# Kernel optimization log

Measured on AMD Instinct MI355X. Metric: run time of the kernel, lower is better.

Reference implementation:

```python
import jax
import jax.numpy as jnp
from jax import lax


D_MODEL = 2048
BATCH = 1
SEQ = 8192
DEPTH = 4

ML_HEADS = 4
ML_DIM = D_MODEL // 16
ML_WIDTH = ML_HEADS * ML_DIM
ML_CONV = 3
FORGET_BIAS_LO = 3.0
FORGET_BIAS_HI = 6.0
NEG_INIT = -1e30
RET_HEADS = 4
RET_QK = D_MODEL // 32
RET_V = D_MODEL // 16
RET_WIDTH = RET_HEADS * RET_V
RET_DECAY_BASE = 5.0
MLA_HEADS = 8
MLA_NOPE = D_MODEL // 16
ROPE_DIM = D_MODEL // 32
MLA_V = D_MODEL // 16
MLA_Q_RANK = D_MODEL // 4
MLA_KV_RANK = D_MODEL // 8
MLA_WIDTH = MLA_HEADS * MLA_V
MIX_WIDTH = ML_WIDTH + RET_WIDTH + MLA_WIDTH
IN_SIZES = (ML_WIDTH, ML_WIDTH, ML_WIDTH, ML_WIDTH, 4 * ML_HEADS,
            RET_HEADS * RET_QK, RET_HEADS * RET_QK, RET_WIDTH, RET_WIDTH,
            MLA_Q_RANK, MLA_KV_RANK, ROPE_DIM)
IN_WIDTH = sum(IN_SIZES)
D_FF = 4 * D_MODEL
CHUNK = 128
Q_BLOCK = 128
ROPE_THETA = 10000.0
EPS = 1e-6


def _split_points():
    pts, acc = [], 0
    for s in IN_SIZES[:-1]:
        acc += s
        pts.append(acc)
    return pts


def _rms(x, g):
    xf = x.astype(jnp.float32)
    y = xf * lax.rsqrt(jnp.mean(xf * xf, axis=-1, keepdims=True) + EPS)
    return (y * g.astype(jnp.float32)).astype(x.dtype)


def _head_rms(h, g):
    B, S, H, d = h.shape
    hf = h.astype(jnp.float32)
    y = hf * lax.rsqrt(jnp.mean(hf * hf, axis=-1, keepdims=True) + EPS)
    return y.reshape(B, S, H * d) * g.astype(jnp.float32)


def _rope_tables(positions):
    half = ROPE_DIM // 2
    inv = ROPE_THETA ** (-jnp.arange(half, dtype=jnp.float32) / half)
    ang = positions.astype(jnp.float32)[..., None] * inv
    return jnp.cos(ang)[:, :, None, :], jnp.sin(ang)[:, :, None, :]


def _apply_rope(x, cos, sin):
    x1, x2 = jnp.split(x.astype(jnp.float32), 2, axis=-1)
    return jnp.concatenate([x1 * cos - x2 * sin, x2 * cos + x1 * sin], axis=-1).astype(x.dtype)


def _centred_conv(x, w):
    K = w.shape[0]
    pad = K // 2
    S = x.shape[1]
    xp = jnp.pad(x, ((0, 0), (pad, pad), (0, 0)))
    return sum(xp[:, j:j + S] * w[j] for j in range(K))


def _mlstm_chunkwise(q, k, v, log_i, log_f):
    B, H, S, d = q.shape
    nc = S // CHUNK
    qc = (q * d ** -0.5).reshape(B, H, nc, CHUNK, d)
    kc = k.reshape(B, H, nc, CHUNK, d)
    vc = v.reshape(B, H, nc, CHUNK, d)
    lic = log_i.reshape(B, H, nc, CHUNK)
    b = jnp.cumsum(log_f.reshape(B, H, nc, CHUNK), axis=-1)
    b_last = b[..., -1]
    w_end = b_last[..., None] - b + lic
    m_loc = jnp.max(w_end, axis=-1)
    e_end = jnp.exp(w_end - m_loc[..., None])
    c_loc = jnp.einsum('bhnld,bhnle,bhnl->bhnde', kc, vc, e_end)
    n_loc = jnp.einsum('bhnld,bhnl->bhnd', kc, e_end)

    def step(carry, inp):
        c, n, m = carry
        c_l, n_l, m_l, b_l = inp
        m_new = jnp.maximum(b_l + m, m_l)
        a = jnp.exp(b_l + m - m_new)
        g = jnp.exp(m_l - m_new)
        c_new = a[..., None, None] * c + g[..., None, None] * c_l
        n_new = a[..., None] * n + g[..., None] * n_l
        return (c_new, n_new, m_new), (c, n, m)

    init = (jnp.zeros((B, H, d, d), jnp.float32), jnp.zeros((B, H, d), jnp.float32),
            jnp.full((B, H), NEG_INIT, jnp.float32))
    xs = (jnp.moveaxis(c_loc, 2, 0), jnp.moveaxis(n_loc, 2, 0),
          jnp.moveaxis(m_loc, 2, 0), jnp.moveaxis(b_last, 2, 0))
    _, (c_st, n_st, m_st) = lax.scan(step, init, xs)
    c_st = jnp.moveaxis(c_st, 0, 2)
    n_st = jnp.moveaxis(n_st, 0, 2)
    m_st = jnp.moveaxis(m_st, 0, 2)

    mask = jnp.tril(jnp.ones((CHUNK, CHUNK), dtype=bool))
    d_log = jnp.where(mask, b[..., :, None] - b[..., None, :] + lic[..., None, :], -jnp.inf)
    inter_log = b + m_st[..., None]
    m_t = jnp.maximum(jnp.max(d_log, axis=-1), inter_log)
    w_intra = jnp.exp(d_log - m_t[..., None])
    w_inter = jnp.exp(inter_log - m_t)
    s = jnp.einsum('bhnld,bhnsd->bhnls', qc, kc) * w_intra
    num = (jnp.einsum('bhnls,bhnse->bhnle', s, vc)
           + w_inter[..., None] * jnp.einsum('bhnld,bhnde->bhnle', qc, c_st))
    den = jnp.sum(s, axis=-1) + w_inter * jnp.einsum('bhnld,bhnd->bhnl', qc, n_st)
    h = num / jnp.maximum(jnp.abs(den), jnp.exp(-m_t))[..., None]
    return h.reshape(B, H, S, d)


def _retention_chunkwise(q, k, v, log_gamma):
    B, H, S, dk = q.shape
    dv = v.shape[-1]
    nc = S // CHUNK
    qc = q.reshape(B, H, nc, CHUNK, dk)
    kc = k.reshape(B, H, nc, CHUNK, dk)
    vc = v.reshape(B, H, nc, CHUNK, dv)
    idx = jnp.arange(CHUNK, dtype=jnp.float32)
    diff = idx[:, None] - idx[None, :]
    lower = diff >= 0
    decay = jnp.where(lower[None], jnp.exp(jnp.where(lower, diff, 0.0)[None] * log_gamma[:, None, None]), 0.0)
    scores = jnp.einsum('bhnld,bhnsd->bhnls', qc, kc) * decay[None, :, None]
    y_intra = jnp.einsum('bhnls,bhnse->bhnle', scores, vc)
    zeta = jnp.exp((CHUNK - 1.0 - idx)[None, :] * log_gamma[:, None])
    r_loc = jnp.einsum('bhnld,bhnle,hl->bhnde', kc, vc, zeta)
    chunk_decay = jnp.exp(CHUNK * log_gamma)[None, :, None, None]

    def step(r, r_l):
        return chunk_decay * r + r_l, r

    _, r_start = lax.scan(step, jnp.zeros((B, H, dk, dv), jnp.float32), jnp.moveaxis(r_loc, 2, 0))
    r_start = jnp.moveaxis(r_start, 0, 2)
    inner = jnp.exp((idx + 1.0)[None, :] * log_gamma[:, None])
    y_inter = jnp.einsum('bhnld,bhnde->bhnle', qc, r_start) * inner[None, :, None, :, None]
    return (y_intra + y_inter).reshape(B, H, S, dv)


def _mlstm_group(q, k, v, o, gates, b_gates, w_conv, g_out):
    B, S, _ = q.shape
    qk = jax.nn.silu(_centred_conv(jnp.concatenate([q, k], axis=-1), w_conv))
    q, k = jnp.split(qk, 2, axis=-1)

    def to_heads(t):
        return t.astype(jnp.float32).reshape(B, S, ML_HEADS, ML_DIM).transpose(0, 2, 1, 3)

    qh, kh, vh = to_heads(q), to_heads(k), to_heads(v)
    gp = (gates + b_gates).astype(jnp.float32).reshape(B, S, 4, ML_HEADS).transpose(2, 0, 3, 1)
    i_fwd, f_fwd, i_bwd, f_bwd = gp[0], gp[1], gp[2], gp[3]

    def flip(t):
        return jnp.flip(t, axis=2)

    h_fwd = _mlstm_chunkwise(qh, kh, vh, i_fwd, jax.nn.log_sigmoid(f_fwd))
    h_bwd = flip(_mlstm_chunkwise(flip(qh), flip(kh), flip(vh), flip(i_bwd), jax.nn.log_sigmoid(flip(f_bwd))))
    h = (h_fwd + h_bwd).transpose(0, 2, 1, 3)
    return (jax.nn.sigmoid(o.astype(jnp.float32)) * _head_rms(h, g_out)).astype(v.dtype)


def _retention_group(q, k, v, g, cos, sin, g_out):
    B, S, _ = q.shape
    qh = _apply_rope(q.reshape(B, S, RET_HEADS, RET_QK), cos, sin).astype(jnp.float32).transpose(0, 2, 1, 3)
    kh = (_apply_rope(k.reshape(B, S, RET_HEADS, RET_QK), cos, sin).astype(jnp.float32)
          * RET_QK ** -0.5).transpose(0, 2, 1, 3)
    vh = v.astype(jnp.float32).reshape(B, S, RET_HEADS, RET_V).transpose(0, 2, 1, 3)
    log_gamma = jnp.log1p(-jnp.exp2(-RET_DECAY_BASE - jnp.arange(RET_HEADS, dtype=jnp.float32)))

    def flip(t):
        return jnp.flip(t, axis=2)

    y = (_retention_chunkwise(qh, kh, vh, log_gamma)
         + flip(_retention_chunkwise(flip(qh), flip(kh), flip(vh), log_gamma[::-1])))
    y = y.transpose(0, 2, 1, 3)
    return (jax.nn.silu(g.astype(jnp.float32)) * _head_rms(y, g_out)).astype(v.dtype)


def _mla_group(c_q, c_kv, k_rope, cos, sin, g_q_norm, w_q_up, g_kv_norm, w_kv_up):
    B, S, _ = c_q.shape
    q = (_rms(c_q, g_q_norm) @ w_q_up).reshape(B, S, MLA_HEADS, MLA_NOPE + ROPE_DIM)
    q = jnp.concatenate([q[..., :MLA_NOPE], _apply_rope(q[..., MLA_NOPE:], cos, sin)], axis=-1)
    kv = (_rms(c_kv, g_kv_norm) @ w_kv_up).reshape(B, S, MLA_HEADS, MLA_NOPE + MLA_V)
    k_nope, v = kv[..., :MLA_NOPE], kv[..., MLA_NOPE:]
    k_r = _apply_rope(k_rope[:, :, None, :], cos, sin)
    k = jnp.concatenate([k_nope, jnp.broadcast_to(k_r, (B, S, MLA_HEADS, ROPE_DIM))], axis=-1)
    scale = (MLA_NOPE + ROPE_DIM) ** -0.5
    nb = S // Q_BLOCK
    q_blocks = q.reshape(B, nb, Q_BLOCK, MLA_HEADS, MLA_NOPE + ROPE_DIM).transpose(1, 0, 2, 3, 4)

    def attend(qb):
        s = jnp.einsum('bqhd,bkhd->bhqk', qb, k).astype(jnp.float32) * scale
        p = jax.nn.softmax(s, axis=-1)
        return jnp.einsum('bhqk,bkhd->bqhd', p.astype(v.dtype), v)

    o = lax.map(attend, q_blocks)
    return o.transpose(1, 0, 2, 3, 4).reshape(B, S, MLA_WIDTH)


def _mixer(h, cos, sin, w_in, b_gates, w_conv, g_ml_out, g_ret_out, g_q_norm, w_q_up,
           g_kv_norm, w_kv_up, w_out):
    proj = h @ w_in
    (ml_q, ml_k, ml_v, ml_o, ml_gates, r_q, r_k, r_v, r_g,
     c_q, c_kv, k_rope) = jnp.split(proj, _split_points(), axis=-1)
    y_ml = _mlstm_group(ml_q, ml_k, ml_v, ml_o, ml_gates, b_gates, w_conv, g_ml_out)
    y_ret = _retention_group(r_q, r_k, r_v, r_g, cos, sin, g_ret_out)
    y_mla = _mla_group(c_q, c_kv, k_rope, cos, sin, g_q_norm, w_q_up, g_kv_norm, w_kv_up)
    y = jnp.concatenate([y_ml.astype(h.dtype), y_ret.astype(h.dtype), y_mla.astype(h.dtype)], axis=-1)
    return y @ w_out


def setup_inputs(seed: int = 0) -> dict:
    key = jax.random.key(seed)
    ks = jax.random.split(key, 20)

    def nrm(k, shape, scale):
        return jax.random.normal(k, shape, jnp.float32) * scale

    def gain(k, shape):
        return 1.0 + 0.02 * jax.random.normal(k, shape, jnp.float32)

    x = nrm(ks[0], (BATCH, SEQ, D_MODEL), 1.0)
    positions = (jax.random.randint(ks[1], (BATCH, 1), 0, 1024, dtype=jnp.int32)
                 + jnp.arange(SEQ, dtype=jnp.int32)[None, :]).astype(jnp.int32)
    forget = jnp.linspace(FORGET_BIAS_LO, FORGET_BIAS_HI, ML_HEADS, dtype=jnp.float32)
    zeros = jnp.zeros((ML_HEADS,), jnp.float32)
    b_gates = jnp.concatenate([zeros, forget, zeros, forget])[None, :] + nrm(ks[2], (DEPTH, 4 * ML_HEADS), 0.1)
    return {
        'x': x,
        'positions': positions,
        'g_mix': gain(ks[3], (DEPTH, D_MODEL)),
        'w_in': nrm(ks[4], (DEPTH, D_MODEL, IN_WIDTH), D_MODEL ** -0.5),
        'b_gates': b_gates,
        'w_conv': nrm(ks[5], (DEPTH, ML_CONV, 2 * ML_WIDTH), ML_CONV ** -0.5),
        'g_ml_out': gain(ks[6], (DEPTH, ML_WIDTH)),
        'g_ret_out': gain(ks[7], (DEPTH, RET_WIDTH)),
        'g_q_norm': gain(ks[8], (DEPTH, MLA_Q_RANK)),
        'w_q_up': nrm(ks[9], (DEPTH, MLA_Q_RANK, MLA_HEADS * (MLA_NOPE + ROPE_DIM)), MLA_Q_RANK ** -0.5),
        'g_kv_norm': gain(ks[10], (DEPTH, MLA_KV_RANK)),
        'w_kv_up': nrm(ks[11], (DEPTH, MLA_KV_RANK, MLA_HEADS * (MLA_NOPE + MLA_V)), MLA_KV_RANK ** -0.5),
        'w_out': nrm(ks[12], (DEPTH, MIX_WIDTH, D_MODEL), MIX_WIDTH ** -0.5),
        'g_ffn': gain(ks[13], (DEPTH, D_MODEL)),
        'w_ff1': nrm(ks[14], (DEPTH, D_MODEL, D_FF), D_MODEL ** -0.5),
# ... rest of the reference not shown
```

## Files before the change

kernel.hip:

```cpp
#include <hip/hip_runtime.h>
#include <hip/hip_cooperative_groups.h>
#include <cstdio>
#include <cstdint>
namespace cg = cooperative_groups;

typedef unsigned short bf16_t;
typedef short bf16x8 __attribute__((ext_vector_type(8)));
typedef short s16x4 __attribute__((ext_vector_type(4)));
typedef float f32x4 __attribute__((ext_vector_type(4)));
typedef float f32x16 __attribute__((ext_vector_type(16)));
typedef unsigned u32x4 __attribute__((ext_vector_type(4)));
typedef unsigned u32x2 __attribute__((ext_vector_type(2)));
typedef int i32x8 __attribute__((ext_vector_type(8)));
#define LAS __attribute__((address_space(3)))

constexpr int S_ = 8192, DM = 2048, NPROJ = 4432, NPROJP = 4608, DFF = 8192, NLAYER = 4;
constexpr float EPS_ = 1e-6f;
constexpr int LDS_BYTES = 147456;

constexpr int PC_MLQ = 0, PC_MLK = 512, PC_MLV = 1024, PC_MLO = 1536, PC_GATE = 2048, PC_RQ = 2064, PC_RK = 2320, PC_RV = 2576, PC_RG = 3088,
              PC_CQ = 3600, PC_CKV = 4112, PC_KR = 4368;

constexpr size_t SZ_WIN = (size_t)NPROJP * DM * 2, SZ_WQ = (size_t)1536 * 512 * 2, SZ_WKV = (size_t)2048 * 256 * 2, SZ_WOUT = (size_t)DM * DM * 2,
                 SZ_W1 = (size_t)DFF * DM * 2, SZ_W2 = (size_t)DM * DFF * 2;
// ... 297 lines not shown
    __device__ __forceinline__ void operator()(const f32x4 (&acc)[2][2][4][2], const Unit& u, int wr, int wc, int fr, int fq, LAS unsigned char* lds, int par, int npm, int tid) const {
        const int row0 = u.pm * BM + wr * 64 + fr;
        if (u.pn < 4) {
            unsigned char* d0 = Q + ((size_t)(u.pn * 2) * S_ + row0) * 192 + wc * 32 + 8 * fq;
#pragma unroll
            for (int ai = 0; ai < 2; ++ai)
#pragma unroll
                for (int m = 0; m < 4; ++m)
#pragma unroll
                    for (int bj = 0; bj < 2; ++bj) { const f32x4 v0 = acc[ai][bj][m][0], v1 = acc[ai][bj][m][1];
                        const float f[8] = {v0[0], v0[1], v0[2], v0[3], v1[0], v1[1], v1[2], v1[3]};
                        *(u32x2*)(d0 + (size_t)(ai * HALF + m * 16) * 192 + (size_t)bj * S_ * 192) = pack8_fp8(f); }
        } else {
            const int jj0 = (wc & 1) * 32 + 8 * fq, j0 = jj0 >> 1;
            unsigned char* d0 = Q + ((size_t)((u.pn - 4) * 4 + (wc >> 1)) * S_ + row0) * 192 + 128 + jj0;
            const float* c0 = rc + (size_t)row0 * 32 + j0; const float* s0 = rs + (size_t)row0 * 32 + j0;
            f32x4 cv[2][4], sv[2][4];
#pragma unroll
            for (int ai = 0; ai < 2; ++ai)
#pragma unroll
                for (int m = 0; m < 4; ++m) { const int ro = ai * HALF + m * 16; cv[ai][m] = *(const f32x4*)(c0 + ro * 32); sv[ai][m] = *(const f32x4*)(s0 + ro * 32); }
#pragma unroll
            for (int ai = 0; ai < 2; ++ai)
#pragma unroll
                for (int m = 0; m < 4; ++m) { const int ro = ai * HALF + m * 16; const f32x4 c = cv[ai][m], s = sv[ai][m];
#pragma unroll
                    for (int bj = 0; bj < 2; ++bj) { const f32x4 v0 = acc[ai][bj][m][0], v1 = acc[ai][bj][m][1];
                        const float f[8] = {v0[0] * c[0] - v0[1] * s[0], v0[1] * c[0] + v0[0] * s[0], v0[2] * c[1] - v0[3] * s[1], v0[3] * c[1] + v0[2] * s[1],
                                            v1[0] * c[2] - v1[1] * s[2], v1[1] * c[2] + v1[0] * s[2], v1[2] * c[3] - v1[3] * s[3], v1[3] * c[3] + v1[2] * s[3]};
                        *(u32x2*)(d0 + (size_t)ro * 192 + (size_t)bj * 2 * S_ * 192) = pack8_fp8(f); } }
        }
    }
};
struct EpiKVup {
    static constexpr bool PERM = true, PRE = false;
    __device__ __forceinline__ unsigned long long prefetch(int, int) const { return 0ull; }
    __device__ __forceinline__ void stash(unsigned long long, LAS unsigned char*, int, int) const {}
    unsigned char* Kb; bf16_t* Vb;
    template <int LD> __device__ __forceinline__ void put(const f32x4 (&acc)[2][2][4][2], bf16_t* d0) const {
#pragma unroll
        for (int ai = 0; ai < 2; ++ai)
#pragma unroll
            for (int m = 0; m < 4; ++m)
#pragma unroll
                for (int bj = 0; bj < 2; ++bj) { const f32x4 v0 = acc[ai][bj][m][0], v1 = acc[ai][bj][m][1];
                    u32x4 w; w.x = cvt_pk_bf16(v0[0], v0[1]); w.y = cvt_pk_bf16(v0[2], v0[3]); w.z = cvt_pk_bf16(v1[0], v1[1]); w.w = cvt_pk_bf16(v1[2], v1[3]);
                    *(u32x4*)(d0 + (size_t)(ai * HALF + m * 16) * LD + (size_t)bj * S_ * LD) = w; }
    }
    __device__ __forceinline__ void operator()(const f32x4 (&acc)[2][2][4][2], const Unit& u, int wr, int wc, int fr, int fq, LAS unsigned char* lds, int par, int npm, int tid) const {
        const int row0 = u.pm * BM + wr * 64 + fr;
        if (u.pn < 4) { unsigned char* d0 = Kb + ((size_t)(u.pn * 2) * S_ + row0) * 192 + wc * 32 + 8 * fq;
#pragma unroll
            for (int ai = 0; ai < 2; ++ai)
#pragma unroll
                for (int m = 0; m < 4; ++m)
#pragma unroll
                    for (int bj = 0; bj < 2; ++bj) { const f32x4 v0 = acc[ai][bj][m][0], v1 = acc[ai][bj][m][1];
                        const float f[8] = {v0[0], v0[1], v0[2], v0[3], v1[0], v1[1], v1[2], v1[3]};
                        *(u32x2*)(d0 + (size_t)(ai * HALF + m * 16) * 192 + (size_t)bj * S_ * 192) = pack8_fp8(f); } }
        else put<128>(acc, Vb + ((size_t)((u.pn - 4) * 2) * S_ + row0) * 128 + wc * 32 + 8 * fq);
    }
};
}

namespace att {
constexpr int DQ = 192, DV = 128, NW = 8, QBLK = 32, KVBLK = 64;
constexpr float SCALE = 0.07216878364870322f;
constexpr float THR = 8.f;
#ifndef ATT_SDEPTH
#define ATT_SDEPTH 1
#endif
constexpr int SDEPTH = ATT_SDEPTH;
#ifndef ATT_NQREG
#define ATT_NQREG 12
#endif
constexpr int NQREG = ATT_NQREG;
constexpr int LDQ = 192, LDKK = 192, LDVV = 128, LDO = 2048;
constexpr int SHM_V = KVBLK * DV * 2, SHM_K = KVBLK * 208, SHM_QR = 2 * SHM_V + 2 * SHM_K + NW * 64 * 4, SHM_ATTN = SHM_QR + NW * (12 - NQREG) * 64 * 16;
#define KSWZ(row, colB) ((row) * 208 + (colB))
#define SBAR() __builtin_amdgcn_sched_barrier(0)
__device__ __forceinline__ int crow(int r, int hi) { return (r & 3) + 8 * (r >> 2) + 4 * hi; }
__device__ __forceinline__ void partialSM(f32x16& p0, f32x16& p1, float& m_reg, float& mn, float& alpha) {
  constexpr float C = SCALE * 1.4426950408889634f;
  float pmax = p0[0]; for (int r = 1; r < 16; ++r) pmax = fmaxf(pmax, p0[r]); for (int r = 0; r < 16; ++r) pmax = fmaxf(pmax, p1[r]);
  { auto rr = __builtin_amdgcn_permlane32_swap(__float_as_uint(pmax), __float_as_uint(pmax), false, false);
    pmax = fmaxf(__uint_as_float(rr[0]), __uint_as_float(rr[1])); }
  if (__builtin_expect(__all(pmax - m_reg <= THR / SCALE), 1)) { mn = m_reg; alpha = 1.f; }
  else { mn = fmaxf(m_reg, pmax); alpha = __builtin_amdgcn_exp2f((m_reg - mn) * C); m_reg = mn; }
  float mnC = -mn * C;
  for (int r = 0; r < 16; ++r) p0[r] = fmaf(p0[r], C, mnC); for (int r = 0; r < 16; ++r) p1[r] = fmaf(p1[r], C, mnC);
  for (int r = 0; r < 16; ++r) p0[r] = __builtin_amdgcn_exp2f(p0[r]);
}
__device__ __forceinline__ void finishSM(f32x16& p0, f32x16& p1, float alpha, float& l_reg, bf16x8& pa0, bf16x8& pa1, bf16x8& pa2, bf16x8& pa3) {
  for (int r = 0; r < 16; ++r) p1[r] = __builtin_amdgcn_exp2f(p1[r]);
  float ps = 0; for (int r = 0; r < 16; ++r) ps += p0[r]; for (int r = 0; r < 16; ++r) ps += p1[r];
  { auto rr = __builtin_amdgcn_permlane32_swap(__float_as_uint(ps), __float_as_uint(ps), false, false);
    ps = __uint_as_float(rr[0]) + __uint_as_float(rr[1]); }
  l_reg = l_reg * alpha + ps;
#define PK4(P, BASE, OUT) do { unsigned a0 = cvt_pk_bf16(P[BASE + 0], P[BASE + 1]), a1 = cvt_pk_bf16(P[BASE + 2], P[BASE + 3]);   \
    unsigned b0 = cvt_pk_bf16(P[BASE + 4], P[BASE + 5]), b1 = cvt_pk_bf16(P[BASE + 6], P[BASE + 7]);                              \
    auto r0 = __builtin_amdgcn_permlane32_swap(a0, b0, false, false); auto r1 = __builtin_amdgcn_permlane32_swap(a1, b1, false, false); \
    u32x4 w = {r0[0], r1[0], r0[1], r1[1]}; OUT = *reinterpret_cast<bf16x8*>(&w); } while (0)
  PK4(p0, 0, pa0); PK4(p0, 8, pa1); PK4(p1, 0, pa2); PK4(p1, 8, pa3);
#undef PK4
}
__device__ __forceinline__ void qkt(f32x16& p0, f32x16& p1, const unsigned char* Ks, const i32x8* qr, int r32, int hi) {
  p0 = f32x16{}; p1 = f32x16{};
#pragma unroll
  for (int m = 0; m < 3; ++m) { const int cb = m * 64 + hi * 32;
    const u32x4 a0 = *reinterpret_cast<const u32x4*>(Ks + KSWZ(r32, cb)), a1 = *reinterpret_cast<const u32x4*>(Ks + KSWZ(r32, cb) + 16);
    const u32x4 c0 = *reinterpret_cast<const u32x4*>(Ks + KSWZ(32 + r32, cb)), c1 = *reinterpret_cast<const u32x4*>(Ks + KSWZ(32 + r32, cb) + 16);
    const i32x8 b0 = {(int)a0.x, (int)a0.y, (int)a0.z, (int)a0.w, (int)a1.x, (int)a1.y, (int)a1.z, (int)a1.w};
    const i32x8 b1 = {(int)c0.x, (int)c0.y, (int)c0.z, (int)c0.w, (int)c1.x, (int)c1.y, (int)c1.z, (int)c1.w};
    p0 = __builtin_amdgcn_mfma_scale_f32_32x32x64_f8f6f4(b0, qr[m], p0, 0, 0, 0, 0x7F7F7F7F, 0, 0x7F7F7F7F);
    p1 = __builtin_amdgcn_mfma_scale_f32_32x32x64_f8f6f4(b1, qr[m], p1, 0, 0, 0, 0x7F7F7F7F, 0, 0x7F7F7F7F); }
}
__device__ __forceinline__ int v_st(int k, int c) { const int kk = (k & ~0xC) | ((k & 4) << 1) | ((k & 8) >> 1); return ((kk >> 3) * 4 + (c >> 5)) * 512 + ((kk & 7) * 32 + (c & 31)) * 2; }
__device__ __forceinline__ int v_rd_base(int lane) { return ((lane & 3) << 3) | (((lane >> 2) & 3) << 6) | (((lane >> 4) & 1) << 5) | (((lane >> 5) & 1) << 8); }
constexpr int v_rd_off(int d0, int ks, int half) { return d0 * 512 + ks * 4096 + half * 2048; }
template <int OFF> __device__ __forceinline__ s16x4 tr_read(int vb) {
  s16x4 r; asm volatile("ds_read_b64_tr_b16 %0, %1 offset:%2" : "=&v"(r) : "v"(vb), "i"(OFF) : "memory"); return r;
}
template <int D0> __device__ __forceinline__ void pv_one(f32x16& od, int vb, bf16x8 pa0, bf16x8 pa1, bf16x8 pa2, bf16x8 pa3) {
  const s16x4 l0 = tr_read<v_rd_off(D0, 0, 0)>(vb), h0 = tr_read<v_rd_off(D0, 0, 1)>(vb), l1 = tr_read<v_rd_off(D0, 1, 0)>(vb), h1 = tr_read<v_rd_off(D0, 1, 1)>(vb);
  const s16x4 l2 = tr_read<v_rd_off(D0, 2, 0)>(vb), h2 = tr_read<v_rd_off(D0, 2, 1)>(vb), l3 = tr_read<v_rd_off(D0, 3, 0)>(vb), h3 = tr_read<v_rd_off(D0, 3, 1)>(vb);
  asm volatile("s_waitcnt lgkmcnt(0)" ::: "memory"); SBAR();
#define PK(L, H) (bf16x8){L[0], L[1], L[2], L[3], H[0], H[1], H[2], H[3]}
  od = __builtin_amdgcn_mfma_f32_32x32x16_bf16(pa0, PK(l0, h0), od, 0, 0, 0);
  od = __builtin_amdgcn_mfma_f32_32x32x16_bf16(pa1, PK(l1, h1), od, 0, 0, 0);
  od = __builtin_amdgcn_mfma_f32_32x32x16_bf16(pa2, PK(l2, h2), od, 0, 0, 0);
  od = __builtin_amdgcn_mfma_f32_32x32x16_bf16(pa3, PK(l3, h3), od, 0, 0, 0);
#undef PK
}
__device__ __forceinline__ void pv_d0(f32x16* o, int vb, bf16x8 pa0, bf16x8 pa1, bf16x8 pa2, bf16x8 pa3) {
  pv_one<0>(o[0], vb, pa0, pa1, pa2, pa3); pv_one<1>(o[1], vb, pa0, pa1, pa2, pa3); pv_one<2>(o[2], vb, pa0, pa1, pa2, pa3); pv_one<3>(o[3], vb, pa0, pa1, pa2, pa3);
}
__device__ __forceinline__ void attn_body(const unsigned char* __restrict__ Qb, const unsigned char* __restrict__ Kh, const bf16_t* __restrict__ Vh,
                                          bf16_t* __restrict__ Ob, int seq, char* lds) {
  const int tid = ltid(), wid = tid >> 6, lane = tid & 63, r32 = lane & 31, hi = lane >> 5;
  bf16_t* V_lds = (bf16_t*)lds; unsigned char* K_lds = (unsigned char*)(lds + 2 * SHM_V);
  float* ws = (float*)(lds + 2 * SHM_V + 2 * SHM_K) + wid * 64; float* li_l = ws; float* al_l = ws + 32;
  float m_reg = -1e30f, l_reg = 0; f32x16 o[4] = {}; i32x8 qr[3];
  const unsigned char* Qw = Qb + (long)(wid * QBLK + r32) * 192 + hi * 32;
#pragma unroll
  for (int m = 0; m < 3; ++m) { const u32x4 a0 = *reinterpret_cast<const u32x4*>(Qw + m * 64), a1 = *reinterpret_cast<const u32x4*>(Qw + m * 64 + 16);
    qr[m] = (i32x8){(int)a0.x, (int)a0.y, (int)a0.z, (int)a0.w, (int)a1.x, (int)a1.y, (int)a1.z, (int)a1.w}; }
  const int sr = tid >> 4, sc = (tid & 15) * 8, vst0 = v_st(sr, sc), vst1 = v_st(32 + sr, sc);
  const int kw0 = KSWZ(tid / 12, (tid % 12) * 16), kw1 = KSWZ((tid + 512) / 12, ((tid + 512) % 12) * 16);
  const bool k2 = tid < 256;
  const int vb0 = (int)(uintptr_t)V_lds + v_rd_base(lane);
  struct { bf16x8 vs0, vs1; u32x4 ks0, ks1; } sr_[SDEPTH];
#define SLOAD(i, k0) do { sr_[i].vs0 = *(const bf16x8*)(&Vh[(long)((k0) + sr) * LDVV + sc]); sr_[i].vs1 = *(const bf16x8*)(&Vh[(long)((k0) + 32 + sr) * LDVV + sc]); \
    { const unsigned char* kt_ = Kh + (size_t)(k0) * 192; sr_[i].ks0 = *(const u32x4*)(kt_ + tid * 16); if (k2) sr_[i].ks1 = *(const u32x4*)(kt_ + 8192 + tid * 16); } } while (0)
#define SWRITE(b, i) do { *(bf16x8*)((char*)V_lds + (b) * SHM_V + vst0) = sr_[i].vs0;          \
    *(bf16x8*)((char*)V_lds + (b) * SHM_V + vst1) = sr_[i].vs1;               \
    { unsigned char* kd_ = K_lds + (b) * SHM_K; u32x2 lo_ = {sr_[i].ks0.x, sr_[i].ks0.y}, hi_ = {sr_[i].ks0.z, sr_[i].ks0.w}; \
      *(u32x2*)(kd_ + kw0) = lo_; *(u32x2*)(kd_ + kw0 + 8) = hi_; \
      if (k2) { u32x2 lo2_ = {sr_[i].ks1.x, sr_[i].ks1.y}, hi2_ = {sr_[i].ks1.z, sr_[i].ks1.w}; *(u32x2*)(kd_ + kw1) = lo2_; *(u32x2*)(kd_ + kw1 + 8) = hi2_; } } } while (0)
#define SWAIT() do { if constexpr (SDEPTH == 2) asm volatile("s_waitcnt vmcnt(5)" ::: "memory"); else asm volatile("s_waitcnt vmcnt(0)" ::: "memory"); } while (0)
#define RESC(a) do { if (__any((a) < 1.f)) { if (hi == 0) al_l[r32] = (a); asm volatile("s_waitcnt lgkmcnt(0)" ::: "memory"); \
    for (int d = 0; d < 4; ++d) for (int r = 0; r < 16; ++r) o[d][r] *= al_l[crow(r, hi)]; } } while (0)
  f32x16 pA0, pA1, pB0, pB1; float mnA, mnB, alA, alB; bf16x8 pa0, pa1, pa2, pa3; const int NT = seq / KVBLK;
  constexpr int SE = 0, SO = SDEPTH - 1;
  SLOAD(SE, 0); asm volatile("s_waitcnt vmcnt(0)" ::: "memory"); SWRITE(0, SE); __syncthreads();
  qkt(pA0, pA1, K_lds, qr, r32, hi); partialSM(pA0, pA1, m_reg, mnA, alA);
  SLOAD(SO, KVBLK); if constexpr (SDEPTH == 2) { if (2 < NT) SLOAD(SE, 2 * KVBLK); }
  SWAIT(); SWRITE(1, SO); __syncthreads();
  for (int j = 1; j + 1 < NT; j += 2) {
    SBAR(); qkt(pB0, pB1, K_lds + SHM_K, qr, r32, hi);
    finishSM(pA0, pA1, alA, l_reg, pa0, pa1, pa2, pa3); SBAR();
    SLOAD(SO, (j + SDEPTH) * KVBLK); SBAR();
    pv_d0(o, vb0, pa0, pa1, pa2, pa3); partialSM(pB0, pB1, m_reg, mnB, alB);
    __syncthreads(); SWAIT(); SWRITE(0, SE);
    RESC(alB); __syncthreads();
    SBAR(); qkt(pA0, pA1, K_lds, qr, r32, hi);
    finishSM(pB0, pB1, alB, l_reg, pa0, pa1, pa2, pa3); SBAR();
    if (SDEPTH == 1 || j + 3 < NT) SLOAD(SE, (j + 1 + SDEPTH) * KVBLK); SBAR();
    pv_d0(o, vb0 + (int)SHM_V, pa0, pa1, pa2, pa3); partialSM(pA0, pA1, m_reg, mnA, alA);
    __syncthreads(); SWAIT(); SWRITE(1, SO);
    RESC(alA); __syncthreads();
  }
  SBAR(); qkt(pB0, pB1, K_lds + SHM_K, qr, r32, hi);
  finishSM(pA0, pA1, alA, l_reg, pa0, pa1, pa2, pa3); SBAR();
  pv_d0(o, vb0, pa0, pa1, pa2, pa3); partialSM(pB0, pB1, m_reg, mnB, alB);
  __syncthreads(); RESC(alB);
  finishSM(pB0, pB1, alB, l_reg, pa0, pa1, pa2, pa3); SBAR();
  pv_d0(o, vb0 + (int)SHM_V, pa0, pa1, pa2, pa3);
  if (hi == 0) li_l[r32] = l_reg; asm volatile("s_waitcnt lgkmcnt(0)" ::: "memory");
  float rli[16];
#pragma unroll
  for (int r = 0; r < 16; ++r) rli[r] = __builtin_amdgcn_rcpf(li_l[crow(r, hi)]);
  bf16_t* Ow = Ob + (long)(wid * QBLK) * LDO;
#pragma unroll
  for (int r = 0; r < 16; ++r) { int orow = crow(r, hi);
    for (int d0 = 0; d0 < 4; ++d0) Ow[(long)orow * LDO + d0 * 32 + r32] = f2bf(o[d0][r] * rli[r]); }
  asm volatile("s_waitcnt vmcnt(0)" ::: "memory");
  __syncthreads();
#undef SLOAD
#undef SWRITE
#undef SWAIT
#undef RESC
}
}

template <int K, int NT>
__device__ __forceinline__ void mma_tile(f32x4 (&acc)[4][NT], const LAS bf16_t* A, int lda, const LAS bf16_t* Bt, int ldb, int wr, int wc, int fr, int fq) {
#pragma unroll 1
    for (int k0 = 0; k0 < K; k0 += 32) {
        bf16x8 a[4], b[NT];
#pragma unroll
        for (int m = 0; m < 4; ++m) a[m] = *(const LAS bf16x8*)(A + (64 * wr + 16 * m + fr) * lda + k0 + fq * 8);
#pragma unroll
        for (int n = 0; n < NT; ++n) b[n] = *(const LAS bf16x8*)(Bt + (16 * NT * wc + 16 * n + fr) * ldb + k0 + fq * 8);
#pragma unroll
        for (int m = 0; m < 4; ++m)
#pragma unroll
            for (int n = 0; n < NT; ++n) acc[m][n] = __builtin_amdgcn_mfma_f32_16x16x32_bf16(a[m], b[n], acc[m][n], 0, 0, 0);
    }
}
template <int NT> __device__ __forceinline__ void zero_acc(f32x4 (&acc)[4][NT]) {
#pragma unroll
    for (int m = 0; m < 4; ++m)
#pragma unroll
        for (int n = 0; n < NT; ++n) acc[m][n] = (f32x4){0.f, 0.f, 0.f, 0.f};
// ... 486 lines not shown
__global__ void __launch_bounds__(512) mega_fwd(Params p) {
    extern __shared__ __attribute__((aligned(16))) unsigned char lds_raw[];
    LAS unsigned char* lds = (LAS unsigned char*)lds_raw;
    cg::grid_group grid = cg::this_grid();
    const int G = gridDim.x;
    volatile LAS unsigned* xst = (volatile LAS unsigned*)(lds + LDS_BYTES - 16);
    if (threadIdx.x == 0) { xst[0] = 0u; xst[1] = 0u; }
    if (blockIdx.x == 0) { unsigned* bw = (unsigned*)(p.ws + OFF_BAR); for (int i = threadIdx.x; i < XCD_BAR_WORDS; i += 512) bw[i] = 0u; __threadfence(); }
    __syncthreads();
    XcdBarrier xbar; xbar.bar = (unsigned*)(p.ws + OFF_BAR); xbar.x = 0; xbar.st = xst;
    for (int ph = p.ph_lo; ph < p.ph_hi; ++ph) {
        if (ph > p.ph_lo) { if (ph == p.ph_lo + 1) { grid.sync(); xbar = xcd_barrier_post((unsigned*)(p.ws + OFF_BAR), xst); } else xcd_barrier(xbar); }
        const int bx = lbid();
        unsigned char* ws = p.ws; asm volatile("" : "+s"(ws));
        Bufs B;
        B.H = (bf16_t*)(ws + OFF_H); B.Y = (bf16_t*)(ws + OFF_Y); B.QKML = (bf16_t*)(ws + OFF_QKML); B.RQK = (bf16_t*)(ws + OFF_RQK); B.CQN = (bf16_t*)(ws + OFF_CQN);
        B.CKVN = (bf16_t*)(ws + OFF_CKVN); B.CST = (bf16_t*)(ws + OFF_CST); B.RST = (bf16_t*)(ws + OFF_RST); B.PROJ = (bf16_t*)(ws + OFF_PROJ);
        B.Q = (bf16_t*)(ws + OFF_Q); B.K = (bf16_t*)(ws + OFF_K); B.V = (bf16_t*)(ws + OFF_V); B.ACT = (bf16_t*)(ws + OFF_ACT);
        B.X = (float*)(ws + OFF_X); B.RC = (float*)(ws + OFF_ROPE); B.RS = B.RC + S_ * 32; B.G = (float*)(ws + OFF_G); B.CLOC = (float*)(ws + OFF_CLOC);
        B.NLOC = (float*)(ws + OFF_NLOC); B.NST = (float*)(ws + OFF_NST); B.MLOC = (float*)(ws + OFF_MLOC); B.BLAST = (float*)(ws + OFF_BLAST); B.MST = (float*)(ws + OFF_MST);
        B.RLOC = (float*)(ws + OFF_RLOC); B.Wl = nullptr;
        unsigned long long* ssqa = (unsigned long long*)(ws + OFF_SSQA); unsigned long long* ssqb = (unsigned long long*)(ws + OFF_SSQB);
        if (ph == 0) { convert_phase(p, lds); continue; }
        if (ph == NPHASE - 1) { final_phase(B.H, p.g_final, p.out); continue; }
        const int l = (ph - 1) / NSUB, sub = (ph - 1) % NSUB;
        unsigned char* Wl = ws + OFF_W + (size_t)l * SZ_WL;
        pg8::StaticOrder so;
        switch (sub) {
        case 0: { so.init(S_, NPROJP - 512, G, bx, 6, 2); pg8::Gemm g{B.H, (const bf16_t*)(Wl + WO_IN), S_, NPROJP, DM}; pg8::EpiBf16<0> e{B.PROJ, NPROJP, ssqa}; pg8::gemm_phase(lds, g, so, e); } break;
        case 1: prep_phase(p, B, l); break;
        case 2: {
            if (bx < 192) { so.init(S_, 1536, 192, bx); pg8::Gemm g{B.CQN, (const bf16_t*)(Wl + WO_Q), S_, 1536, 512}; pg8::EpiQup e{(unsigned char*)B.Q, B.RC, B.RS}; pg8::gemm_phase(lds, g, so, e); }
            else { so.init(S_, 512, 64, bx - 192, 0, 6); pg8::Gemm g{B.H, (const bf16_t*)(Wl + WO_IN), S_, NPROJP, DM}; pg8::EpiBf16<0> e{B.PROJ, NPROJP, ssqa}; pg8::gemm_phase(lds, g, so, e); }
            { so.init(S_, 2048, G, bx); pg8::Gemm g{B.CKVN, (const bf16_t*)(Wl + WO_KV), S_, 2048, 256}; pg8::EpiKVup e{(unsigned char*)B.K, B.V}; pg8::gemm_phase(lds, g, so, e); }
            if (bx < 192) for (int it = bx; it < 1024; it += 192) { if (it < 512) mlstm_local(B, it, lds); else ret_local(B, it - 512, lds); }
        } break;
        case 3: { scan_phase(B);
            for (int i = bx * 512 + ltid(); i < S_; i += G * 512) { ssqa[i] = 0ull; ssqb[i] = 0ull; } } break;
        case 4: {
            for (int it = bx; it < 256; it += G) mlstm_out(B, p.g_ml_out + l * 512, it, lds);
            for (int it = bx; it < 256; it += G) ret_out(B, p.g_ret_out + l * 512, it, lds);
            for (int it = bx; it < 256; it += G) { const int h = it & 7, qb = it >> 3;
                att::attn_body((const unsigned char*)B.Q + ((size_t)h * S_ + qb * 256) * 192, (const unsigned char*)B.K + (size_t)h * S_ * 192, B.V + (size_t)h * S_ * 128,
                               B.Y + (size_t)(qb * 256) * DM + 1024 + h * 128, S_, (char*)lds_raw); }
        } break;
        case 5: { so.init(S_, DM, G, bx); pg8::Gemm g{B.Y, (const bf16_t*)(Wl + WO_OUT), S_, DM, DM};
 pg8::EpiResid e{B.H, ssqb, DM}; pg8::gemm_phase(lds, g, so, e); } break;
        case 6: { so.init(S_, DFF, G, bx); pg8::Gemm g{B.H, (const bf16_t*)(Wl + WO_1), S_, DFF, DM}; pg8::EpiBf16<1> e{B.ACT, DFF, ssqb}; pg8::gemm_phase(lds, g, so, e); } break;
        case 7: { so.init(S_, DM, G, bx); pg8::Gemm g{B.ACT, (const bf16_t*)(Wl + WO_2), S_, DM, DFF};
            pg8::EpiResid e{B.H, ssqa, DM}; pg8::gemm_phase(lds, g, so, e); } break;
        }
    }
}

#ifndef MK_MULTI
#define MK_MULTI 0
#endif
extern "C" void kernel_launch(void* const* d_in, const int* in_sizes, int n_in, void* d_out, int out_size, void* d_ws, size_t ws_size, hipStream_t stream) {
    static int grid = 0;
    if (grid == 0) {
        if (n_in != 17 || out_size != S_ * DM || ws_size < WS_END) { fprintf(stderr, "kernel_launch: unexpected shapes: n_in %d out %d ws %zu (need %zu)\n", n_in, out_size, ws_size, (size_t)WS_END); grid = -1; return; }
        int dev = 0, cus = 0, per_cu = 0;
        hipGetDevice(&dev); hipDeviceGetAttribute(&cus, hipDeviceAttributeMultiprocessorCount, dev);
        if (hipFuncSetAttribute((const void*)mega_fwd, hipFuncAttributeMaxDynamicSharedMemorySize, LDS_BYTES) != hipSuccess) { fprintf(stderr, "kernel_launch: hipFuncSetAttribute failed\n"); grid = -1; return; }
        if (hipOccupancyMaxActiveBlocksPerMultiprocessor(&per_cu, (const void*)mega_fwd, 512, LDS_BYTES) != hipSuccess || per_cu < 1) { fprintf(stderr, "kernel_launch: occupancy query says %d\n", per_cu); per_cu = 1; }
        (void)hipGetLastError();
        grid = cus * 1;
        fprintf(stderr, "kernel_launch: cus %d per_cu %d grid %d\n", cus, per_cu, grid);
    }
    if (grid < 0) return;
    Params p{};
    p.x = (const float*)d_in[0]; p.pos = (const int*)d_in[1]; p.g_mix = (const float*)d_in[2]; p.w_in = (const float*)d_in[3]; p.b_gates = (const float*)d_in[4];
    p.w_conv = (const float*)d_in[5]; p.g_ml_out = (const float*)d_in[6]; p.g_ret_out = (const float*)d_in[7]; p.g_q_norm = (const float*)d_in[8]; p.w_q_up = (const float*)d_in[9];
    p.g_kv_norm = (const float*)d_in[10]; p.w_kv_up = (const float*)d_in[11]; p.w_out = (const float*)d_in[12]; p.g_ffn = (const float*)d_in[13]; p.w_ff1 = (const float*)d_in[14];
    p.w_ff2 = (const float*)d_in[15]; p.g_final = (const float*)d_in[16]; p.out = (float*)d_out; p.ws = (unsigned char*)d_ws;
#if MK_MULTI
// ... 9 lines not shown
```

Before: 4.779 ms.

## Switch attention PV product to FP8 with transposed FP8 V layout

The KV up-projection is split so K-nope is produced by one set of blocks and V by another, where V is computed as a transposed GEMM (W^T · CKV) and stored as FP8 in a [head, dim, seq] layout. The attention kernel now packs softmax probabilities to FP8 (with a +5 exponent bias and matching output rescale) and uses the scaled FP8 MFMA for P·V, loading V with plain reads instead of transpose LDS reads. The rescale threshold is also lowered from 8 to 2 to keep FP8 probabilities in range. This halves V bandwidth and doubles MFMA throughput for PV, but adds quantization error and may trigger more rescales.

```diff
diff --git a/kernel.hip b/kernel.hip
--- a/kernel.hip
+++ b/kernel.hip
@@ -353,33 +353,39 @@
         }
     }
 };
-struct EpiKVup {
+struct EpiKnope {
     static constexpr bool PERM = true, PRE = false;
     __device__ __forceinline__ unsigned long long prefetch(int, int) const { return 0ull; }
     __device__ __forceinline__ void stash(unsigned long long, LAS unsigned char*, int, int) const {}
-    unsigned char* Kb; bf16_t* Vb;
-    template <int LD> __device__ __forceinline__ void put(const f32x4 (&acc)[2][2][4][2], bf16_t* d0) const {
-#pragma unroll
-        for (int ai = 0; ai < 2; ++ai)
-#pragma unroll
-            for (int m = 0; m < 4; ++m)
-#pragma unroll
-                for (int bj = 0; bj < 2; ++bj) { const f32x4 v0 = acc[ai][bj][m][0], v1 = acc[ai][bj][m][1];
-                    u32x4 w; w.x = cvt_pk_bf16(v0[0], v0[1]); w.y = cvt_pk_bf16(v0[2], v0[3]); w.z = cvt_pk_bf16(v1[0], v1[1]); w.w = cvt_pk_bf16(v1[2], v1[3]);
-                    *(u32x4*)(d0 + (size_t)(ai * HALF + m * 16) * LD + (size_t)bj * S_ * LD) = w; }
-    }
+    unsigned char* Kb;
     __device__ __forceinline__ void operator()(const f32x4 (&acc)[2][2][4][2], const Unit& u, int wr, int wc, int fr, int fq, LAS unsigned char* lds, int par, int npm, int tid) const {
         const int row0 = u.pm * BM + wr * 64 + fr;
-        if (u.pn < 4) { unsigned char* d0 = Kb + ((size_t)(u.pn * 2) * S_ + row0) * 192 + wc * 32 + 8 * fq;
-#pragma unroll
-            for (int ai = 0; ai < 2; ++ai)
-#pragma unroll
-                for (int m = 0; m < 4; ++m)
-#pragma unroll
-                    for (int bj = 0; bj < 2; ++bj) { const f32x4 v0 = acc[ai][bj][m][0], v1 = acc[ai][bj][m][1];
-                        const float f[8] = {v0[0], v0[1], v0[2], v0[3], v1[0], v1[1], v1[2], v1[3]};
-                        *(u32x2*)(d0 + (size_t)(ai * HALF + m * 16) * 192 + (size_t)bj * S_ * 192) = pack8_fp8(f); } }
-        else put<128>(acc, Vb + ((size_t)((u.pn - 4) * 2) * S_ + row0) * 128 + wc * 32 + 8 * fq);
+        unsigned char* d0 = Kb + ((size_t)(u.pn * 2) * S_ + row0) * 192 + wc * 32 + 8 * fq;
+#pragma unroll
+        for (int ai = 0; ai < 2; ++ai)
+#pragma unroll
+            for (int m = 0; m < 4; ++m)
+#pragma unroll
+                for (int bj = 0; bj < 2; ++bj) { const f32x4 v0 = acc[ai][bj][m][0], v1 = acc[ai][bj][m][1];
+                    const float f[8] = {v0[0], v0[1], v0[2], v0[3], v1[0], v1[1], v1[2], v1[3]};
+                    *(u32x2*)(d0 + (size_t)(ai * HALF + m * 16) * 192 + (size_t)bj * S_ * 192) = pack8_fp8(f); }
+    }
+};
+struct EpiVT {
+    static constexpr bool PERM = true, PRE = false;
+    __device__ __forceinline__ unsigned long long prefetch(int, int) const { return 0ull; }
+    __device__ __forceinline__ void stash(unsigned long long, LAS unsigned char*, int, int) const {}
+    unsigned char* Vt;
+    __device__ __forceinline__ void operator()(const f32x4 (&acc)[2][2][4][2], const Unit& u, int wr, int wc, int fr, int fq, LAS unsigned char* lds, int par, int npm, int tid) const {
+        const int row0 = u.pm * BM + wr * 64 + fr, col0 = u.pn * BM + wc * 32 + 8 * fq;
+#pragma unroll
+        for (int ai = 0; ai < 2; ++ai)
+#pragma unroll
+            for (int m = 0; m < 4; ++m)
+#pragma unroll
+                for (int bj = 0; bj < 2; ++bj) { const f32x4 v0 = acc[ai][bj][m][0], v1 = acc[ai][bj][m][1];
+                    const float f[8] = {v0[0], v0[1], v0[2], v0[3], v1[0], v1[1], v1[2], v1[3]};
+                    *(u32x2*)(Vt + (size_t)(row0 + ai * HALF + m * 16) * S_ + col0 + bj * HALF) = pack8_fp8(f); }
     }
 };
 }
@@ -387,7 +393,7 @@
 namespace att {
 constexpr int DQ = 192, DV = 128, NW = 8, QBLK = 32, KVBLK = 64;
 constexpr float SCALE = 0.07216878364870322f;
-constexpr float THR = 8.f;
+constexpr float THR = 2.f;
 #ifndef ATT_SDEPTH
 #define ATT_SDEPTH 1
 #endif
@@ -397,7 +403,7 @@
 #endif
 constexpr int NQREG = ATT_NQREG;
 constexpr int LDQ = 192, LDKK = 192, LDVV = 128, LDO = 2048;
-constexpr int SHM_V = KVBLK * DV * 2, SHM_K = KVBLK * 208, SHM_QR = 2 * SHM_V + 2 * SHM_K + NW * 64 * 4, SHM_ATTN = SHM_QR + NW * (12 - NQREG) * 64 * 16;
+constexpr int SHM_V = DV * 80, SHM_K = KVBLK * 208, SHM_QR = 2 * SHM_V + 2 * SHM_K + NW * 64 * 4, SHM_ATTN = SHM_QR + NW * (12 - NQREG) * 64 * 16;
 #define KSWZ(row, colB) ((row) * 208 + (colB))
 #define SBAR() __builtin_amdgcn_sched_barrier(0)
 __device__ __forceinline__ int crow(int r, int hi) { return (r & 3) + 8 * (r >> 2) + 4 * hi; }
@@ -408,22 +414,21 @@
     pmax = fmaxf(__uint_as_float(rr[0]), __uint_as_float(rr[1])); }
   if (__builtin_expect(__all(pmax - m_reg <= THR / SCALE), 1)) { mn = m_reg; alpha = 1.f; }
   else { mn = fmaxf(m_reg, pmax); alpha = __builtin_amdgcn_exp2f((m_reg - mn) * C); m_reg = mn; }
-  float mnC = -mn * C;
+  float mnC = -mn * C + 5.f;
   for (int r = 0; r < 16; ++r) p0[r] = fmaf(p0[r], C, mnC); for (int r = 0; r < 16; ++r) p1[r] = fmaf(p1[r], C, mnC);
   for (int r = 0; r < 16; ++r) p0[r] = __builtin_amdgcn_exp2f(p0[r]);
 }
-__device__ __forceinline__ void finishSM(f32x16& p0, f32x16& p1, float alpha, float& l_reg, bf16x8& pa0, bf16x8& pa1, bf16x8& pa2, bf16x8& pa3) {
+__device__ __forceinline__ void finishSM(f32x16& p0, f32x16& p1, float alpha, float& l_reg, i32x8& pa) {
   for (int r = 0; r < 16; ++r) p1[r] = __builtin_amdgcn_exp2f(p1[r]);
   float ps = 0; for (int r = 0; r < 16; ++r) ps += p0[r]; for (int r = 0; r < 16; ++r) ps += p1[r];
   { auto rr = __builtin_amdgcn_permlane32_swap(__float_as_uint(ps), __float_as_uint(ps), false, false);
     ps = __uint_as_float(rr[0]) + __uint_as_float(rr[1]); }
   l_reg = l_reg * alpha + ps;
-#define PK4(P, BASE, OUT) do { unsigned a0 = cvt_pk_bf16(P[BASE + 0], P[BASE + 1]), a1 = cvt_pk_bf16(P[BASE + 2], P[BASE + 3]);   \
-    unsigned b0 = cvt_pk_bf16(P[BASE + 4], P[BASE + 5]), b1 = cvt_pk_bf16(P[BASE + 6], P[BASE + 7]);                              \
-    auto r0 = __builtin_amdgcn_permlane32_swap(a0, b0, false, false); auto r1 = __builtin_amdgcn_permlane32_swap(a1, b1, false, false); \
-    u32x4 w = {r0[0], r1[0], r0[1], r1[1]}; OUT = *reinterpret_cast<bf16x8*>(&w); } while (0)
-  PK4(p0, 0, pa0); PK4(p0, 8, pa1); PK4(p1, 0, pa2); PK4(p1, 8, pa3);
-#undef PK4
+#pragma unroll
+  for (int i = 0; i < 4; ++i) { int w0 = 0, w1 = 0;
+    w0 = __builtin_amdgcn_cvt_pk_fp8_f32(p0[4 * i], p0[4 * i + 1], w0, false); w0 = __builtin_amdgcn_cvt_pk_fp8_f32(p0[4 * i + 2], p0[4 * i + 3], w0, true);
+    w1 = __builtin_amdgcn_cvt_pk_fp8_f32(p1[4 * i], p1[4 * i + 1], w1, false); w1 = __builtin_amdgcn_cvt_pk_fp8_f32(p1[4 * i + 2], p1[4 * i + 3], w1, true);
+    pa[i] = w0; pa[4 + i] = w1; }
 }
 __device__ __forceinline__ void qkt(f32x16& p0, f32x16& p1, const unsigned char* Ks, const i32x8* qr, int r32, int hi) {
   p0 = f32x16{}; p1 = f32x16{};
@@ -436,52 +441,39 @@
     p0 = __builtin_amdgcn_mfma_scale_f32_32x32x64_f8f6f4(b0, qr[m], p0, 0, 0, 0, 0x7F7F7F7F, 0, 0x7F7F7F7F);
     p1 = __builtin_amdgcn_mfma_scale_f32_32x32x64_f8f6f4(b1, qr[m], p1, 0, 0, 0, 0x7F7F7F7F, 0, 0x7F7F7F7F); }
 }
-__device__ __forceinline__ int v_st(int k, int c) { const int kk = (k & ~0xC) | ((k & 4) << 1) | ((k & 8) >> 1); return ((kk >> 3) * 4 + (c >> 5)) * 512 + ((kk & 7) * 32 + (c & 31)) * 2; }
-__device__ __forceinline__ int v_rd_base(int lane) { return ((lane & 3) << 3) | (((lane >> 2) & 3) << 6) | (((lane >> 4) & 1) << 5) | (((lane >> 5) & 1) << 8); }
-constexpr int v_rd_off(int d0, int ks, int half) { return d0 * 512 + ks * 4096 + half * 2048; }
-template <int OFF> __device__ __forceinline__ s16x4 tr_read(int vb) {
-  s16x4 r; asm volatile("ds_read_b64_tr_b16 %0, %1 offset:%2" : "=&v"(r) : "v"(vb), "i"(OFF) : "memory"); return r;
-}
-template <int D0> __device__ __forceinline__ void pv_one(f32x16& od, int vb, bf16x8 pa0, bf16x8 pa1, bf16x8 pa2, bf16x8 pa3) {
-  const s16x4 l0 = tr_read<v_rd_off(D0, 0, 0)>(vb), h0 = tr_read<v_rd_off(D0, 0, 1)>(vb), l1 = tr_read<v_rd_off(D0, 1, 0)>(vb), h1 = tr_read<v_rd_off(D0, 1, 1)>(vb);
-  const s16x4 l2 = tr_read<v_rd_off(D0, 2, 0)>(vb), h2 = tr_read<v_rd_off(D0, 2, 1)>(vb), l3 = tr_read<v_rd_off(D0, 3, 0)>(vb), h3 = tr_read<v_rd_off(D0, 3, 1)>(vb);
-  asm volatile("s_waitcnt lgkmcnt(0)" ::: "memory"); SBAR();
-#define PK(L, H) (bf16x8){L[0], L[1], L[2], L[3], H[0], H[1], H[2], H[3]}
-  od = __builtin_amdgcn_mfma_f32_32x32x16_bf16(pa0, PK(l0, h0), od, 0, 0, 0);
-  od = __builtin_amdgcn_mfma_f32_32x32x16_bf16(pa1, PK(l1, h1), od, 0, 0, 0);
-  od = __builtin_amdgcn_mfma_f32_32x32x16_bf16(pa2, PK(l2, h2), od, 0, 0, 0);
-  od = __builtin_amdgcn_mfma_f32_32x32x16_bf16(pa3, PK(l3, h3), od, 0, 0, 0);
-#undef PK
-}
-__device__ __forceinline__ void pv_d0(f32x16* o, int vb, bf16x8 pa0, bf16x8 pa1, bf16x8 pa2, bf16x8 pa3) {
-  pv_one<0>(o[0], vb, pa0, pa1, pa2, pa3); pv_one<1>(o[1], vb, pa0, pa1, pa2, pa3); pv_one<2>(o[2], vb, pa0, pa1, pa2, pa3); pv_one<3>(o[3], vb, pa0, pa1, pa2, pa3);
-}
-__device__ __forceinline__ void attn_body(const unsigned char* __restrict__ Qb, const unsigned char* __restrict__ Kh, const bf16_t* __restrict__ Vh,
+__device__ __forceinline__ void pv_d0(f32x16* o, const unsigned char* Vs, const i32x8& pa, int r32, int hi) {
+#pragma unroll
+  for (int d0 = 0; d0 < 4; ++d0) { const unsigned char* vp = Vs + (32 * d0 + r32) * 80 + hi * 32;
+    const u32x4 a0 = *reinterpret_cast<const u32x4*>(vp), a1 = *reinterpret_cast<const u32x4*>(vp + 16);
+    const i32x8 vb = {(int)a0.x, (int)a0.y, (int)a0.z, (int)a0.w, (int)a1.x, (int)a1.y, (int)a1.z, (int)a1.w};
+    o[d0] = __builtin_amdgcn_mfma_scale_f32_32x32x64_f8f6f4(pa, vb, o[d0], 0, 0, 0, 0x7A7A7A7A, 0, 0x7F7F7F7F); }
+}
+__device__ __forceinline__ void attn_body(const unsigned char* __restrict__ Qb, const unsigned char* __restrict__ Kh, const unsigned char* __restrict__ Vt,
                                           bf16_t* __restrict__ Ob, int seq, char* lds) {
   const int tid = ltid(), wid = tid >> 6, lane = tid & 63, r32 = lane & 31, hi = lane >> 5;
-  bf16_t* V_lds = (bf16_t*)lds; unsigned char* K_lds = (unsigned char*)(lds + 2 * SHM_V);
+  unsigned char* V_lds = (unsigned char*)lds; unsigned char* K_lds = (unsigned char*)(lds + 2 * SHM_V);
   float* ws = (float*)(lds + 2 * SHM_V + 2 * SHM_K) + wid * 64; float* li_l = ws; float* al_l = ws + 32;
   float m_reg = -1e30f, l_reg = 0; f32x16 o[4] = {}; i32x8 qr[3];
   const unsigned char* Qw = Qb + (long)(wid * QBLK + r32) * 192 + hi * 32;
 #pragma unroll
   for (int m = 0; m < 3; ++m) { const u32x4 a0 = *reinterpret_cast<const u32x4*>(Qw + m * 64), a1 = *reinterpret_cast<const u32x4*>(Qw + m * 64 + 16);
     qr[m] = (i32x8){(int)a0.x, (int)a0.y, (int)a0.z, (int)a0.w, (int)a1.x, (int)a1.y, (int)a1.z, (int)a1.w}; }
-  const int sr = tid >> 4, sc = (tid & 15) * 8, vst0 = v_st(sr, sc), vst1 = v_st(32 + sr, sc);
+  const unsigned char* vsrc = Vt + (size_t)(tid >> 2) * S_ + (tid & 3) * 16;
+  const int vw = (tid >> 2) * 80 + ((tid & 3) >> 1) * 16 + (tid & 1) * 8;
   const int kw0 = KSWZ(tid / 12, (tid % 12) * 16), kw1 = KSWZ((tid + 512) / 12, ((tid + 512) % 12) * 16);
   const bool k2 = tid < 256;
-  const int vb0 = (int)(uintptr_t)V_lds + v_rd_base(lane);
-  struct { bf16x8 vs0, vs1; u32x4 ks0, ks1; } sr_[SDEPTH];
-#define SLOAD(i, k0) do { sr_[i].vs0 = *(const bf16x8*)(&Vh[(long)((k0) + sr) * LDVV + sc]); sr_[i].vs1 = *(const bf16x8*)(&Vh[(long)((k0) + 32 + sr) * LDVV + sc]); \
+  struct { u32x4 vs, ks0, ks1; } sr_[SDEPTH];
+#define SLOAD(i, k0) do { sr_[i].vs = *(const u32x4*)(vsrc + (k0)); \
     { const unsigned char* kt_ = Kh + (size_t)(k0) * 192; sr_[i].ks0 = *(const u32x4*)(kt_ + tid * 16); if (k2) sr_[i].ks1 = *(const u32x4*)(kt_ + 8192 + tid * 16); } } while (0)
-#define SWRITE(b, i) do { *(bf16x8*)((char*)V_lds + (b) * SHM_V + vst0) = sr_[i].vs0;          \
-    *(bf16x8*)((char*)V_lds + (b) * SHM_V + vst1) = sr_[i].vs1;               \
+#define SWRITE(b, i) do { { unsigned char* vd_ = V_lds + (b) * SHM_V + vw; \
+      *(unsigned*)(vd_) = sr_[i].vs.x; *(unsigned*)(vd_ + 32) = sr_[i].vs.y; *(unsigned*)(vd_ + 4) = sr_[i].vs.z; *(unsigned*)(vd_ + 36) = sr_[i].vs.w; } \
     { unsigned char* kd_ = K_lds + (b) * SHM_K; u32x2 lo_ = {sr_[i].ks0.x, sr_[i].ks0.y}, hi_ = {sr_[i].ks0.z, sr_[i].ks0.w}; \
       *(u32x2*)(kd_ + kw0) = lo_; *(u32x2*)(kd_ + kw0 + 8) = hi_; \
       if (k2) { u32x2 lo2_ = {sr_[i].ks1.x, sr_[i].ks1.y}, hi2_ = {sr_[i].ks1.z, sr_[i].ks1.w}; *(u32x2*)(kd_ + kw1) = lo2_; *(u32x2*)(kd_ + kw1 + 8) = hi2_; } } } while (0)
-#define SWAIT() do { if constexpr (SDEPTH == 2) asm volatile("s_waitcnt vmcnt(5)" ::: "memory"); else asm volatile("s_waitcnt vmcnt(0)" ::: "memory"); } while (0)
+#define SWAIT() do { if constexpr (SDEPTH == 2) asm volatile("s_waitcnt vmcnt(3)" ::: "memory"); else asm volatile("s_waitcnt vmcnt(0)" ::: "memory"); } while (0)
 #define RESC(a) do { if (__any((a) < 1.f)) { if (hi == 0) al_l[r32] = (a); asm volatile("s_waitcnt lgkmcnt(0)" ::: "memory"); \
     for (int d = 0; d < 4; ++d) for (int r = 0; r < 16; ++r) o[d][r] *= al_l[crow(r, hi)]; } } while (0)
-  f32x16 pA0, pA1, pB0, pB1; float mnA, mnB, alA, alB; bf16x8 pa0, pa1, pa2, pa3; const int NT = seq / KVBLK;
+  f32x16 pA0, pA1, pB0, pB1; float mnA, mnB, alA, alB; i32x8 pa; const int NT = seq / KVBLK;
   constexpr int SE = 0, SO = SDEPTH - 1;
   SLOAD(SE, 0); asm volatile("s_waitcnt vmcnt(0)" ::: "memory"); SWRITE(0, SE); __syncthreads();
   qkt(pA0, pA1, K_lds, qr, r32, hi); partialSM(pA0, pA1, m_reg, mnA, alA);
@@ -489,28 +481,28 @@
   SWAIT(); SWRITE(1, SO); __syncthreads();
   for (int j = 1; j + 1 < NT; j += 2) {
     SBAR(); qkt(pB0, pB1, K_lds + SHM_K, qr, r32, hi);
-    finishSM(pA0, pA1, alA, l_reg, pa0, pa1, pa2, pa3); SBAR();
+    finishSM(pA0, pA1, alA, l_reg, pa); SBAR();
     SLOAD(SO, (j + SDEPTH) * KVBLK); SBAR();
-    pv_d0(o, vb0, pa0, pa1, pa2, pa3); partialSM(pB0, pB1, m_reg, mnB, alB);
+    pv_d0(o, V_lds, pa, r32, hi); partialSM(pB0, pB1, m_reg, mnB, alB);
     __syncthreads(); SWAIT(); SWRITE(0, SE);
     RESC(alB); __syncthreads();
     SBAR(); qkt(pA0, pA1, K_lds, qr, r32, hi);
-    finishSM(pB0, pB1, alB, l_reg, pa0, pa1, pa2, pa3); SBAR();
+    finishSM(pB0, pB1, alB, l_reg, pa); SBAR();
     if (SDEPTH == 1 || j + 3 < NT) SLOAD(SE, (j + 1 + SDEPTH) * KVBLK); SBAR();
-    pv_d0(o, vb0 + (int)SHM_V, pa0, pa1, pa2, pa3); partialSM(pA0, pA1, m_reg, mnA, alA);
+    pv_d0(o, V_lds + SHM_V, pa, r32, hi); partialSM(pA0, pA1, m_reg, mnA, alA);
     __syncthreads(); SWAIT(); SWRITE(1, SO);
     RESC(alA); __syncthreads();
   }
   SBAR(); qkt(pB0, pB1, K_lds + SHM_K, qr, r32, hi);
-  finishSM(pA0, pA1, alA, l_reg, pa0, pa1, pa2, pa3); SBAR();
-  pv_d0(o, vb0, pa0, pa1, pa2, pa3); partialSM(pB0, pB1, m_reg, mnB, alB);
+  finishSM(pA0, pA1, alA, l_reg, pa); SBAR();
+  pv_d0(o, V_lds, pa, r32, hi); partialSM(pB0, pB1, m_reg, mnB, alB);
   __syncthreads(); RESC(alB);
-  finishSM(pB0, pB1, alB, l_reg, pa0, pa1, pa2, pa3); SBAR();
-  pv_d0(o, vb0 + (int)SHM_V, pa0, pa1, pa2, pa3);
+  finishSM(pB0, pB1, alB, l_reg, pa); SBAR();
+  pv_d0(o, V_lds + SHM_V, pa, r32, hi);
   if (hi == 0) li_l[r32] = l_reg; asm volatile("s_waitcnt lgkmcnt(0)" ::: "memory");
   float rli[16];
 #pragma unroll
-  for (int r = 0; r < 16; ++r) rli[r] = __builtin_amdgcn_rcpf(li_l[crow(r, hi)]);
+  for (int r = 0; r < 16; ++r) rli[r] = 32.f * __builtin_amdgcn_rcpf(li_l[crow(r, hi)]);
   bf16_t* Ow = Ob + (long)(wid * QBLK) * LDO;
 #pragma unroll
   for (int r = 0; r < 16; ++r) { int orow = crow(r, hi);
@@ -1063,7 +1055,8 @@
         case 2: {
             if (bx < 192) { so.init(S_, 1536, 192, bx); pg8::Gemm g{B.CQN, (const bf16_t*)(Wl + WO_Q), S_, 1536, 512}; pg8::EpiQup e{(unsigned char*)B.Q, B.RC, B.RS}; pg8::gemm_phase(lds, g, so, e); }
             else { so.init(S_, 512, 64, bx - 192, 0, 6); pg8::Gemm g{B.H, (const bf16_t*)(Wl + WO_IN), S_, NPROJP, DM}; pg8::EpiBf16<0> e{B.PROJ, NPROJP, ssqa}; pg8::gemm_phase(lds, g, so, e); }
-            { so.init(S_, 2048, G, bx); pg8::Gemm g{B.CKVN, (const bf16_t*)(Wl + WO_KV), S_, 2048, 256}; pg8::EpiKVup e{(unsigned char*)B.K, B.V}; pg8::gemm_phase(lds, g, so, e); }
+            if (bx < 128) { so.init(S_, 1024, 128, bx); pg8::Gemm g{B.CKVN, (const bf16_t*)(Wl + WO_KV), S_, 1024, 256}; pg8::EpiKnope e{(unsigned char*)B.K}; pg8::gemm_phase(lds, g, so, e); }
+            else { so.init(1024, S_, 128, bx - 128); pg8::Gemm g{(const bf16_t*)(Wl + WO_KV) + (size_t)1024 * 256, B.CKVN, 1024, S_, 256}; pg8::EpiVT e{(unsigned char*)B.V}; pg8::gemm_phase(lds, g, so, e); }
             if (bx < 192) for (int it = bx; it < 1024; it += 192) { if (it < 512) mlstm_local(B, it, lds); else ret_local(B, it - 512, lds); }
         } break;
         case 3: { scan_phase(B);
@@ -1072,7 +1065,7 @@
             for (int it = bx; it < 256; it += G) mlstm_out(B, p.g_ml_out + l * 512, it, lds);
             for (int it = bx; it < 256; it += G) ret_out(B, p.g_ret_out + l * 512, it, lds);
             for (int it = bx; it < 256; it += G) { const int h = it & 7, qb = it >> 3;
-                att::attn_body((const unsigned char*)B.Q + ((size_t)h * S_ + qb * 256) * 192, (const unsigned char*)B.K + (size_t)h * S_ * 192, B.V + (size_t)h * S_ * 128,
+                att::attn_body((const unsigned char*)B.Q + ((size_t)h * S_ + qb * 256) * 192, (const unsigned char*)B.K + (size_t)h * S_ * 192, (const unsigned char*)B.V + (size_t)h * 128 * S_,
                                B.Y + (size_t)(qb * 256) * DM + 1024 + h * 128, S_, (char*)lds_raw); }
         } break;
         case 5: { so.init(S_, DM, G, bx); pg8::Gemm g{B.Y, (const bf16_t*)(Wl + WO_OUT), S_, DM, DM};
```

New measurement: 4.510 ms. 5.6% less time.
